# Performance work log

Measured on AMD Instinct MI355X. Metric: run time of the kernel, lower is better.

## Reference

```python
"""Hybrid decoder block with parallel head groups: an S5 diagonal state-space group and a gated DeltaNet group.

Inputs:
  x : (BATCH, SEQ, D_MODEL) float32 residual stream
  p : (DEPTH, BATCH, SEQ, PLE_DIM) float32 per-layer input embeddings
  plus all learned parameters (stacked over DEPTH).
Output:
  (BATCH, SEQ, D_MODEL) float32, after the final RMSNorm.

Per layer: h += W_out [S5(u_s) * silu(z_s) ; GDN(q,k,v) * silu(z_d)] with all branch inputs taken
from one combined input projection of RMSNorm(h); then h += sigmoid(h W_g) * RMSNorm(p[i] W_p).
"""
import math
import jax, jax.numpy as jnp
from jax import lax

D_MODEL = 1024
BATCH = 16
SEQ = 2048
DEPTH = 1

D_MIX = D_MODEL
D_SSM = D_MIX // 2
D_DN = D_MIX - D_SSM
SSM_GROUP = 16
SSM_GROUPS = D_SSM // SSM_GROUP
SSM_STATE = 64
DN_HEAD_DIM = 128
DN_HEADS = D_DN // DN_HEAD_DIM
DN_CONV = 4
DN_CHUNK = 64
PLE_DIM = 256
NORM_EPS = 1e-6

SPLIT_1 = D_SSM
SPLIT_2 = SPLIT_1 + D_SSM
SPLIT_3 = SPLIT_2 + D_DN
SPLIT_4 = SPLIT_3 + D_DN
SPLIT_5 = SPLIT_4 + D_DN
SPLIT_6 = SPLIT_5 + D_DN
SPLIT_7 = SPLIT_6 + DN_HEADS
D_IN_PROJ = SPLIT_7 + DN_HEADS


def rms_norm(x, g):
    xf = x.astype(jnp.float32)
    y = xf * lax.rsqrt(jnp.mean(xf * xf, axis=-1, keepdims=True) + NORM_EPS)
    return (y * g.astype(jnp.float32)).astype(x.dtype)


def l2_normalize(x):
    return x * lax.rsqrt(jnp.sum(x * x, axis=-1, keepdims=True) + NORM_EPS)


def _complex_linear_combine(earlier, later):
    a1r, a1i, b1r, b1i = earlier
    a2r, a2i, b2r, b2i = later
    ar = a2r * a1r - a2i * a1i
    ai = a2r * a1i + a2i * a1r
    br = a2r * b1r - a2i * b1i + b2r
    bi = a2r * b1i + a2i * b1r + b2i
    return (ar, ai, br, bi)


def s5_branch(u, A_re, A_im, B_re, B_im, C_re, C_im, D, log_dt, w_glu, b_glu):
    """S5 MIMO diagonal SSM per group of 16 channels, ZOH discretisation, then GELU + GLU.
    u: (B, L, D_SSM) -> (B, L, D_SSM) float32"""
    f32 = jnp.float32
    bsz, L, _ = u.shape
    uf = u.astype(f32)
    ug = uf.reshape(bsz, L, SSM_GROUPS, SSM_GROUP)
    dt = jnp.exp(log_dt.astype(f32))[:, None]
    lr = A_re.astype(f32)
    li = A_im.astype(f32)
    mag = jnp.exp(lr * dt)
    ang = li * dt
    ab_r = mag * jnp.cos(ang)
    ab_i = mag * jnp.sin(ang)
    den = lr * lr + li * li
    nr = ab_r - 1.0
    ni = ab_i
    cr = (nr * lr + ni * li) / den
    ci = (ni * lr - nr * li) / den
    Br = B_re.astype(f32)
    Bi = B_im.astype(f32)
    bb_r = cr[..., None] * Br - ci[..., None] * Bi
    bb_i = cr[..., None] * Bi + ci[..., None] * Br
    bu_r = jnp.einsum('gph,blgh->blgp', bb_r, ug)
    bu_i = jnp.einsum('gph,blgh->blgp', bb_i, ug)
    a_r = jnp.broadcast_to(ab_r, (1, L) + ab_r.shape)
    a_i = jnp.broadcast_to(ab_i, (1, L) + ab_i.shape)
    _, _, s_r, s_i = lax.associative_scan(_complex_linear_combine, (a_r, a_i, bu_r, bu_i), axis=1)
    y = (jnp.einsum('ghp,blgp->blgh', C_re.astype(f32), s_r)
         - jnp.einsum('ghp,blgp->blgh', C_im.astype(f32), s_i))
    y = y.reshape(bsz, L, D_SSM) + D.astype(f32) * uf
    y = jax.nn.gelu(y)
    y = y * jax.nn.sigmoid(y @ w_glu.astype(f32) + b_glu.astype(f32))
    return y


def causal_depthwise_conv(x, w):
    K, C = w.shape
    return lax.conv_general_dilated(x, w[:, None, :], window_strides=(1,), padding=((K - 1, 0),),
                                    dimension_numbers=('NWC', 'WIO', 'NWC'), feature_group_count=C)


def chunk_gated_delta_rule(q, k, v, g, beta):
    """q,k: (B,L,H,Dk) (q pre-scaled), v: (B,L,H,Dv), g: log decay (B,L,H), beta: (B,L,H).
    Recurrence S_t = exp(g_t) S_{t-1} (I - beta_t k_t k_t^T) + beta_t k_t v_t^T, o_t = S_t^T q_t."""
    f32 = jnp.float32
    bsz, L, H, Dk = q.shape
    Dv = v.shape[-1]
    C = DN_CHUNK
    N = L // C

    def to_chunks(t):
        return t.reshape(bsz, N, C, H, -1).transpose(0, 1, 3, 2, 4)

    q, k, v = to_chunks(q), to_chunks(k), to_chunks(v)
    g = g.reshape(bsz, N, C, H).transpose(0, 1, 3, 2)
    beta = beta.reshape(bsz, N, C, H).transpose(0, 1, 3, 2)
    g = jnp.cumsum(g, axis=-1)
    causal = jnp.tril(jnp.ones((C, C), dtype=bool))
    strict = jnp.tril(jnp.ones((C, C), dtype=bool), k=-1)
    diff = g[..., :, None] - g[..., None, :]
    decay = jnp.where(causal, jnp.exp(jnp.where(causal, diff, 0.0)), 0.0)
    k_beta = k * beta[..., None]
    v_beta = v * beta[..., None]
    lower = jnp.where(strict, jnp.einsum('bnhid,bnhjd->bnhij', k_beta, k) * decay, 0.0)
    tri = lower + jnp.eye(C, dtype=f32)
    rhs = jnp.concatenate([v_beta, k_beta * jnp.exp(g)[..., None]], axis=-1)
    sol = lax.linalg.triangular_solve(tri, rhs, left_side=True, lower=True, unit_diagonal=True)
    u = sol[..., :Dv]
    w = sol[..., Dv:]
    attn_intra = jnp.where(causal, jnp.einsum('bnhid,bnhjd->bnhij', q, k) * decay, 0.0)

    def step(S, inp):
        q_c, k_c, u_c, w_c, g_c, a_c = inp
        v_new = u_c - jnp.einsum('bhck,bhkv->bhcv', w_c, S)
        o = (jnp.einsum('bhck,bhkv->bhcv', q_c * jnp.exp(g_c)[..., None], S)
             + jnp.einsum('bhij,bhjv->bhiv', a_c, v_new))
        g_last = g_c[..., -1]
        k_dec = k_c * jnp.exp(g_last[..., None] - g_c)[..., None]
        S = S * jnp.exp(g_last)[..., None, None] + jnp.einsum('bhck,bhcv->bhkv', k_dec, v_new)
        return S, o

    xs = tuple(jnp.moveaxis(t, 1, 0) for t in (q, k, u, w, g, attn_intra))
    S0 = jnp.zeros((bsz, H, Dk, Dv), dtype=f32)
    _, o = lax.scan(step, S0, xs)
    o = jnp.moveaxis(o, 0, 1).transpose(0, 1, 3, 2, 4).reshape(bsz, L, H, Dv)
    return o


def gated_deltanet_branch(q, k, v, z, b_raw, a_raw, conv_w, A_log, dt_bias, norm_g):
    """Gated DeltaNet head group. q,k,v,z: (B,L,D_DN); b_raw,a_raw: (B,L,DN_HEADS) -> (B,L,D_DN)"""
    f32 = jnp.float32
    bsz, L, _ = q.shape
    qkv = jnp.concatenate([q, k, v], axis=-1).astype(f32)
    qkv = jax.nn.silu(causal_depthwise_conv(qkv, conv_w.astype(f32)))
    q, k, v = jnp.split(qkv, [D_DN, 2 * D_DN], axis=-1)
    q = l2_normalize(q.reshape(bsz, L, DN_HEADS, DN_HEAD_DIM)) * (DN_HEAD_DIM ** -0.5)
    k = l2_normalize(k.reshape(bsz, L, DN_HEADS, DN_HEAD_DIM))
    v = v.reshape(bsz, L, DN_HEADS, DN_HEAD_DIM)
    beta = jax.nn.sigmoid(b_raw.astype(f32))
    g = -jnp.exp(A_log.astype(f32)) * jax.nn.softplus(a_raw.astype(f32) + dt_bias.astype(f32))
    o = chunk_gated_delta_rule(q, k, v, g, beta)
    zf = z.astype(f32).reshape(bsz, L, DN_HEADS, DN_HEAD_DIM)
    o = rms_norm(o, norm_g) * jax.nn.silu(zf)
    return o.reshape(bsz, L, D_DN)


def setup_inputs(seed: int = 0) -> dict:
    key = jax.random.key(seed)
    ks = jax.random.split(key, 24)
    f32 = jnp.float32
    nrm = lambda k, s, sc: jax.random.normal(k, s, f32) * sc
    x = jax.random.normal(ks[0], (BATCH, SEQ, D_MODEL), f32)
    p = jax.random.normal(ks[1], (DEPTH, BATCH, SEQ, PLE_DIM), f32)
    norm_mix_g = 1.0 + nrm(ks[2], (DEPTH, D_MODEL), 0.02)
    w_in = nrm(ks[3], (DEPTH, D_MODEL, D_IN_PROJ), D_MODEL ** -0.5)
    n_idx = jnp.arange(SSM_STATE, dtype=f32)
    ssm_A_re = -0.5 + nrm(ks[4], (DEPTH, SSM_GROUPS, SSM_STATE), 0.01)
    ssm_A_im = math.pi * n_idx + nrm(ks[5], (DEPTH, SSM_GROUPS, SSM_STATE), 0.01)
    ssm_B_re = nrm(ks[6], (DEPTH, SSM_GROUPS, SSM_STATE, SSM_GROUP), (2 * SSM_GROUP) ** -0.5)
    ssm_B_im = nrm(ks[7], (DEPTH, SSM_GROUPS, SSM_STATE, SSM_GROUP), (2 * SSM_GROUP) ** -0.5)
    ssm_C_re = nrm(ks[8], (DEPTH, SSM_GROUPS, SSM_GROUP, SSM_STATE), SSM_STATE ** -0.5)
    ssm_C_im = nrm(ks[9], (DEPTH, SSM_GROUPS, SSM_GROUP, SSM_STATE), SSM_STATE ** -0.5)
    ssm_D = nrm(ks[10], (DEPTH, D_SSM), 1.0)
    ssm_log_dt = jax.random.uniform(ks[11], (DEPTH, SSM_GROUPS), f32, math.log(1e-3), math.log(1e-1))
    ssm_w_glu = nrm(ks[12], (DEPTH, D_SSM, D_SSM), D_SSM ** -0.5)
    ssm_b_glu = nrm(ks[13], (DEPTH, D_SSM), 0.01)
    dn_conv_w = nrm(ks[14], (DEPTH, DN_CONV, 3 * D_DN), DN_CONV ** -0.5)
    dn_A_log = jnp.log(jax.random.uniform(ks[15], (DEPTH, DN_HEADS), f32, 1.0, 16.0))
    dt0 = jnp.exp(jax.random.uniform(ks[16], (DEPTH, DN_HEADS), f32, math.log(1e-3), math.log(1e-1)))
    dn_dt_bias = dt0 + jnp.log(-jnp.expm1(-dt0))
    dn_norm_g = 1.0 + nrm(ks[17], (DEPTH, DN_HEAD_DIM), 0.02)
    w_out = nrm(ks[18], (DEPTH, D_MIX, D_MODEL), D_MIX ** -0.5)
    w_ple_proj = nrm(ks[19], (DEPTH, PLE_DIM, D_MODEL), PLE_DIM ** -0.5)
    ple_norm_g = 1.0 + nrm(ks[20], (DEPTH, D_MODEL), 0.02)
    w_ple_gate = nrm(ks[21], (DEPTH, D_MODEL, D_MODEL), D_MODEL ** -0.5)
    final_norm_g = 1.0 + nrm(ks[22], (D_MODEL,), 0.02)
    return {"x": x, "p": p, "norm_mix_g": norm_mix_g, "w_in": w_in,
            "ssm_A_re": ssm_A_re, "ssm_A_im": ssm_A_im, "ssm_B_re": ssm_B_re, "ssm_B_im": ssm_B_im,
            "ssm_C_re": ssm_C_re, "ssm_C_im": ssm_C_im, "ssm_D": ssm_D, "ssm_log_dt": ssm_log_dt,
            "ssm_w_glu": ssm_w_glu, "ssm_b_glu": ssm_b_glu,
            "dn_conv_w": dn_conv_w, "dn_A_log": dn_A_log, "dn_dt_bias": dn_dt_bias, "dn_norm_g": dn_norm_g,
            "w_out": w_out, "w_ple_proj": w_ple_proj, "ple_norm_g": ple_norm_g, "w_ple_gate": w_ple_gate,
            "final_norm_g": final_norm_g}


def reference(x, p, norm_mix_g, w_in, ssm_A_re, ssm_A_im, ssm_B_re, ssm_B_im, ssm_C_re, ssm_C_im,
              ssm_D, ssm_log_dt, ssm_w_glu, ssm_b_glu, dn_conv_w, dn_A_log, dn_dt_bias, dn_norm_g,
              w_out, w_ple_proj, ple_norm_g, w_ple_gate, final_norm_g):
    h = x
    for i in range(DEPTH):
        a = rms_norm(h, norm_mix_g[i])
        proj = a @ w_in[i]
        u_s, z_s, q, k, v, z_d, b_raw, a_raw = jnp.split(
            proj, [SPLIT_1, SPLIT_2, SPLIT_3, SPLIT_4, SPLIT_5, SPLIT_6, SPLIT_7], axis=-1)
        y_s = s5_branch(u_s, ssm_A_re[i], ssm_A_im[i], ssm_B_re[i], ssm_B_im[i], ssm_C_re[i],
                        ssm_C_im[i], ssm_D[i], ssm_log_dt[i], ssm_w_glu[i], ssm_b_glu[i])
        y_s = y_s * jax.nn.silu(z_s.astype(jnp.float32))
        y_d = gated_deltanet_branch(q, k, v, z_d, b_raw, a_raw, dn_conv_w[i], dn_A_log[i],
                                    dn_dt_bias[i], dn_norm_g[i])
        mix = jnp.concatenate([y_s, y_d], axis=-1).astype(h.dtype) @ w_out[i]
        h = h + mix
        e = rms_norm(p[i] @ w_ple_proj[i], ple_norm_g[i])
        h = h + jax.nn.sigmoid(h @ w_ple_gate[i]) * e
    return rms_norm(h, final_norm_g)
```

## Files before the change

### kernel.hip

```cpp
#include <hip/hip_runtime.h>
#include <hip/hip_cooperative_groups.h>
#include <cstdio>
namespace cg = cooperative_groups;

#ifndef REP0
#define REP0 1
#endif
#ifndef REP1
#define REP1 1
#endif
#ifndef REP2
#define REP2 1
#endif
#ifndef REP3
#define REP3 1
#endif
#ifndef REP4
#define REP4 1
#endif
#ifndef MULTI_LAUNCH
#define MULTI_LAUNCH 0
#endif

typedef _Float16 h16;
// ... 145 lines not shown
      if (d == 0) KTAB[(size_t)(g * 33) * 256 + tid] = (h16)0.f;
    }
    {
      const int i = 31 - d;
#pragma unroll
      for (int r = 0; r < 4; ++r) {
        int idx = tid + 256 * r, pp = idx >> 4, hp = idx & 15;
        float2 W = sW[pp];
        float br = sBr[pp * 16 + hp], bi = sBi[pp * 16 + hp];
        float wbr = W.x * br - W.y * bi, wbi = W.x * bi + W.y * br;
        ETAB[((size_t)g * 128 + pp) * 512 + i * 16 + hp] = (h16)wbr;
        ETAB[((size_t)g * 128 + 64 + pp) * 512 + i * 16 + hp] = (h16)wbi;
      }
    }
  }
  if (d >= 1) {
    const int j = d - 1;
#pragma unroll
    for (int r = 0; r < 4; ++r) {
      int idx = tid + 256 * r, h = idx >> 6, pp = idx & 63;
      float2 Ap = sAp[pp];
      float cr = sCr[h * 65 + pp], ci = sCi[h * 65 + pp];
      float re = cr * Ap.x - ci * Ap.y, im = cr * Ap.y + ci * Ap.x;
      FTAB[((size_t)g * 512 + j * 16 + h) * 128 + pp] = (h16)re;
      FTAB[((size_t)g * 512 + j * 16 + h) * 128 + 64 + pp] = (h16)(-im);
    }
  }
  __syncthreads();
}

__device__ void phase0(const Params& p, unsigned char* smem) {
  const int bid = blockIdx.x, nb = gridDim.x, tid = threadIdx.x, wid = tid >> 6, lane = tid & 63;
  float* tile = (float*)smem;
  for (int t = bid; t < 1440; t += nb) {
    if (t < 800) transpose_w(p.in[I_WIN], 1024, 3080, 3200, (h16*)(p.ws + OFF_WIN), t, tile);
    else if (t < 864) transpose_w(p.in[I_WGLU], 512, 512, 512, (h16*)(p.ws + OFF_WGLU), t - 800, tile);
    else if (t < 1120) transpose_w(p.in[I_WOUT], 1024, 1024, 1024, (h16*)(p.ws + OFF_WOUT), t - 864, tile);
    else if (t < 1184) transpose_w(p.in[I_WPP], 256, 1024, 1024, (h16*)(p.ws + OFF_WPP), t - 1120, tile);
    else transpose_w(p.in[I_WGATE], 1024, 1024, 1024, (h16*)(p.ws + OFF_WGATE), t - 1184, tile);
  }
  for (int it = bid; it < 32 * 33; it += nb) ssm_table_item(p, it / 33, it % 33, (float*)smem);
  {
    h16* A0 = (h16*)((unsigned char*)p.out + OUT_OFF_A0);
    const float* x = p.in[I_X];
    const float4* g4 = (const float4*)p.in[I_NMG];
    for (int row = bid * 4 + wid; row < T_TOK; row += nb * 4) {
      const float4* xr = (const float4*)(x + (size_t)row * 1024);
      float4 v[4];
      float ss = 0.f;
#pragma unroll
      for (int i = 0; i < 4; ++i) {
        v[i] = xr[lane + i * 64];
        ss += v[i].x * v[i].x + v[i].y * v[i].y + v[i].z * v[i].z + v[i].w * v[i].w;
      }
      ss = wave_sum(ss);
      float rstd = rsqrtf(ss * (1.f / 1024.f) + 1e-6f);
#pragma unroll
      for (int i = 0; i < 4; ++i) {
        float4 g = g4[lane + i * 64];
        h16x4 o;
        o[0] = (h16)(v[i].x * rstd * g.x); o[1] = (h16)(v[i].y * rstd * g.y);
        o[2] = (h16)(v[i].z * rstd * g.z); o[3] = (h16)(v[i].w * rstd * g.w);
        *(h16x4*)(A0 + (size_t)row * 1024 + (lane + i * 64) * 4) = o;
      }
    }
  }
  {
    h16* PB = (h16*)(p.ws + OFF_PB);
    const float4* p4 = (const float4*)p.in[I_P];
    const size_t n4 = (size_t)T_TOK * 256 / 4;
    for (size_t i = (size_t)bid * 256 + tid; i < n4; i += (size_t)nb * 256) {
      float4 v = p4[i];
      h16x4 o;
      o[0] = (h16)v.x; o[1] = (h16)v.y; o[2] = (h16)v.z; o[3] = (h16)v.w;
      *(h16x4*)(PB + i * 4) = o;
    }
  }
}

enum { EPI_PROJ = 0, EPI_GLU, EPI_PLE, EPI_OUT, EPI_GATE };

template <int EPI>
__device__ __forceinline__ void gemm_tile(const Params& p, const h16* __restrict__ A, int lda, const h16* __restrict__ Bt, int ldb,
                                          int K, int brow, int bcol, unsigned char* smem) {
  const int tid = threadIdx.x, wid = tid >> 6, lane = tid & 63, wr = wid >> 1, wc = wid & 1, fr = lane & 15, fq = lane >> 4;
  f32x4 acc[4][4];
#pragma unroll
  for (int m = 0; m < 4; ++m)
#pragma unroll
    for (int n = 0; n < 4; ++n) acc[m][n] = f32x4{0.f, 0.f, 0.f, 0.f};
  const int nk = K / 64;
  const h16* ga[4]; const h16* gb[4];
#pragma unroll
  for (int i = 0; i < 4; ++i) {
    const int L = tid + 256 * i, row = L >> 3, cs = (L & 7) ^ (row & 7);
    ga[i] = A + (size_t)(brow + row) * lda + cs * 8;
    gb[i] = Bt + (size_t)(bcol + row) * ldb + cs * 8;
  }
#define GEMM_STAGE(t_, buf_) do { \
    unsigned char* sa_ = smem + (buf_) * 32768 + tid * 16; \
    _Pragma("unroll") for (int i_ = 0; i_ < 4; ++i_) { \
      __builtin_amdgcn_global_load_lds((const unsigned*)(ga[i_] + (t_) * 64), (unsigned*)(sa_ + i_ * 4096), 16, 0, 0); \
      __builtin_amdgcn_global_load_lds((const unsigned*)(gb[i_] + (t_) * 64), (unsigned*)(sa_ + 16384 + i_ * 4096), 16, 0, 0); \
    } \
  } while (0)
  GEMM_STAGE(0, 0);
  for (int t = 0; t < nk; ++t) {
    asm volatile("s_waitcnt vmcnt(0)" ::: "memory");
    __syncthreads();
    if (t + 1 < nk) GEMM_STAGE(t + 1, (t + 1) & 1);
    const unsigned char* SA = smem + (t & 1) * 32768;
    const unsigned char* SB = SA + 16384;
#pragma unroll
    for (int kk = 0; kk < 2; ++kk) {
      h16x8 af[4], bf[4];
      const int pos = ((kk * 4 + fq) ^ (fr & 7)) << 4;
#pragma unroll
      for (int m = 0; m < 4; ++m) {
        af[m] = *(const h16x8*)(SA + (wr * 64 + m * 16 + fr) * 128 + pos);
        bf[m] = *(const h16x8*)(SB + (wc * 64 + m * 16 + fr) * 128 + pos);
      }
#pragma unroll
      for (int m = 0; m < 4; ++m)
#pragma unroll
        for (int n = 0; n < 4; ++n) acc[m][n] = MFMA(af[m], bf[n], acc[m][n]);
    }
  }
#undef GEMM_STAGE
  __syncthreads();
  float* CT = (float*)smem;
#pragma unroll
  for (int m = 0; m < 4; ++m)
#pragma unroll
    for (int n = 0; n < 4; ++n)
#pragma unroll
      for (int j = 0; j < 4; ++j) CT[(wr * 64 + m * 16 + fq * 4 + j) * 132 + wc * 64 + n * 16 + fr] = acc[m][n][j];
  __syncthreads();
  const int c4 = tid & 31;
#pragma unroll 2
  for (int it = 0; it < 16; ++it) {
    const int rl = it * 8 + (tid >> 5);
    const size_t row = (size_t)brow + rl;
    const int col = bcol + c4 * 4;
    const float4 v = *(const float4*)(CT + rl * 132 + c4 * 4);
    if constexpr (EPI == EPI_PROJ) {
      if (bcol < 3072) {
        h16x4 o; o[0] = (h16)v.x; o[1] = (h16)v.y; o[2] = (h16)v.z; o[3] = (h16)v.w;
        *(h16x4*)((h16*)(p.ws + OFF_PROJ) + row * LDP + col) = o;
      } else if (c4 < 2) {
        *(float4*)((float*)(p.ws + OFF_AB) + row * 8 + c4 * 4) = v;
      }
    } else if constexpr (EPI == EPI_GLU) {
      const h16x4 y = *(const h16x4*)((const h16*)((unsigned char*)p.out + OUT_OFF_YPRE) + row * 512 + col);
      const h16x4 z = *(const h16x4*)((const h16*)(p.ws + OFF_PROJ) + row * LDP + 512 + col);
      const float4 bb = *(const float4*)(p.in[I_BGLU] + col);
      h16x4 o;
      o[0] = (h16)((float)y[0] * sigmoidf_(v.x + bb.x) * siluf_((float)z[0]));
      o[1] = (h16)((float)y[1] * sigmoidf_(v.y + bb.y) * siluf_((float)z[1]));
      o[2] = (h16)((float)y[2] * sigmoidf_(v.z + bb.z) * siluf_((float)z[2]));
      o[3] = (h16)((float)y[3] * sigmoidf_(v.w + bb.w) * siluf_((float)z[3]));
      *(h16x4*)((h16*)(p.ws + OFF_MIXIN) + row * 1024 + col) = o;
    } else if constexpr (EPI == EPI_PLE) {
      h16x4 o; o[0] = (h16)v.x; o[1] = (h16)v.y; o[2] = (h16)v.z; o[3] = (h16)v.w;
      *(h16x4*)((h16*)(p.ws + OFF_EH) + row * 1024 + col) = o;
      float s = v.x * v.x + v.y * v.y + v.z * v.z + v.w * v.w;
      s = sum16(s); s += __shfl_xor(s, 16);
      if (c4 == 0) ((float*)(p.ws + OFF_EPART))[row * 8 + (bcol >> 7)] = s;
    } else if constexpr (EPI == EPI_OUT) {
      const float4 xv = *(const float4*)(p.in[I_X] + row * 1024 + col);
      float4 hv; hv.x = xv.x + v.x; hv.y = xv.y + v.y; hv.z = xv.z + v.z; hv.w = xv.w + v.w;
      h16x4 o; o[0] = (h16)hv.x; o[1] = (h16)hv.y; o[2] = (h16)hv.z; o[3] = (h16)hv.w;
      *(h16x4*)((h16*)(p.ws + OFF_PROJ) + row * 1024 + col) = o;
    } else if constexpr (EPI == EPI_GATE) {
      const float4 e0 = *(const float4*)((const float*)(p.ws + OFF_EPART) + row * 8);
      const float4 e1 = *(const float4*)((const float*)(p.ws + OFF_EPART) + row * 8 + 4);
      const float rs = rsqrtf((e0.x + e0.y + e0.z + e0.w + e1.x + e1.y + e1.z + e1.w) * (1.f / 1024.f) + 1e-6f);
      const h16x4 eh = *(const h16x4*)((const h16*)(p.ws + OFF_EH) + row * 1024 + col);
      const float4 pg = *(const float4*)(p.in[I_PLEG] + col);
      const h16x4 hb = *(const h16x4*)((const h16*)(p.ws + OFF_PROJ) + row * 1024 + col);
      float4 hv;
      hv.x = (float)hb[0] + sigmoidf_(v.x) * ((float)eh[0] * rs * pg.x);
      hv.y = (float)hb[1] + sigmoidf_(v.y) * ((float)eh[1] * rs * pg.y);
      hv.z = (float)hb[2] + sigmoidf_(v.z) * ((float)eh[2] * rs * pg.z);
      hv.w = (float)hb[3] + sigmoidf_(v.w) * ((float)eh[3] * rs * pg.w);
      {
        h16x4 o; o[0] = (h16)hv.x; o[1] = (h16)hv.y; o[2] = (h16)hv.z; o[3] = (h16)hv.w;
        *(h16x4*)((h16*)(p.ws + OFF_MIXIN) + row * 1024 + col) = o;
      }
      float s = hv.x * hv.x + hv.y * hv.y + hv.z * hv.z + hv.w * hv.w;
      s = sum16(s); s += __shfl_xor(s, 16);
      if (c4 == 0) ((float*)(p.ws + OFF_OPART))[row * 8 + (bcol >> 7)] = s;
    }
  }
  __syncthreads();
}

__device__ void ssm_item(const Params& p, int b, int g, unsigned char* smem) {
  float* LOCAL = (float*)smem;
  h16* SPREV = (h16*)(smem + 33792);
  h16* KT = (h16*)(smem + 51200);
  int tid_ = threadIdx.x;
  asm volatile("" : "+v"(tid_));
  const int tid = tid_, w = tid >> 6, lane = tid & 63, fr = lane & 15, fq = lane >> 4;
  const h16* PROJ = (const h16*)(p.ws + OFF_PROJ);
  const h16* Eg = (const h16*)(p.ws + OFF_ETAB) + (size_t)g * 128 * 512;
  const h16* Kg = (const h16*)(p.ws + OFF_KTAB) + (size_t)g * 33 * 256;
  const h16* Fg = (const h16*)(p.ws + OFF_FTAB) + (size_t)g * 512 * 128;
  const float* ALPOW = (const float*)(p.ws + OFF_ALPOW);
  h16* YPRE = (h16*)((unsigned char*)p.out + OUT_OFF_YPRE);
  const int nchunk = w * 16 + fr;
  const size_t tok0 = (size_t)b * SEQ + (size_t)nchunk * 32;
  for (int idx = tid; idx < 33 * 256 / 8; idx += 256) *(h16x8*)(KT + idx * 8) = *(const h16x8*)(Kg + idx * 8);
  h16x8 uf[16];
#pragma unroll
  for (int ks = 0; ks < 16; ++ks) {
    const int i = 2 * ks + (fq >> 1);
    uf[ks] = *(const h16x8*)(PROJ + (tok0 + i) * LDP + g * 16 + (fq & 1) * 8);
  }
  {
    h16x8 ea[8];
#pragma unroll
    for (int ks = 0; ks < 8; ++ks) ea[ks] = *(const h16x8*)(Eg + (size_t)fr * 512 + ks * 32 + fq * 8);
    f32x4 acc = {0.f, 0.f, 0.f, 0.f};
#pragma unroll 1
    for (int it = 0; it < 16; ++it) {
      const int mt = it >> 1, hf = it & 1;
      const int itn = it < 15 ? it + 1 : 15;
      h16x8 en[8];
#pragma unroll
      for (int ks = 0; ks < 8; ++ks) en[ks] = *(const h16x8*)(Eg + (size_t)((itn >> 1) * 16 + fr) * 512 + ((itn & 1) * 8 + ks) * 32 + fq * 8);
      if (hf == 0) {
#pragma unroll
        for (int ks = 0; ks < 8; ++ks) acc = MFMA(ea[ks], uf[ks], acc);
      } else {
#pragma unroll
        for (int ks = 0; ks < 8; ++ks) acc = MFMA(ea[ks], uf[8 + ks], acc);
        *(f32x4*)(LOCAL + nchunk * 132 + mt * 16 + fq * 4) = acc;
        acc = f32x4{0.f, 0.f, 0.f, 0.f};
      }
#pragma unroll
      for (int ks = 0; ks < 8; ++ks) ea[ks] = en[ks];
    }
  }
  __syncthreads();
  if (tid < 64) {
    const int pp = tid;
    const float ar = ALPOW[(g * 64 + pp) * 2], ai = ALPOW[(g * 64 + pp) * 2 + 1];
    float sr = 0.f, si = 0.f;
#pragma unroll 4
    for (int c = 0; c < 64; ++c) {
      SPREV[c * 136 + pp] = (h16)sr;
      SPREV[c * 136 + 64 + pp] = (h16)si;
      float lr = LOCAL[c * 132 + pp], li = LOCAL[c * 132 + 64 + pp];
      float nr = ar * sr - ai * si + lr;
      float ni = ar * si + ai * sr + li;
      sr = nr; si = ni;
    }
  }
  __syncthreads();
  h16x8 sf[4];
#pragma unroll
  for (int ks = 0; ks < 4; ++ks) sf[ks] = *(const h16x8*)(SPREV + nchunk * 136 + ks * 32 + fq * 8);
  const float4 Dv = *(const float4*)(p.in[I_D] + g * 16 + fq * 4);
  h16x8 fa[4];
#pragma unroll
  for (int ks = 0; ks < 4; ++ks) fa[ks] = *(const h16x8*)(Fg + (size_t)fr * 128 + ks * 32 + fq * 8);
  h16x4 u4 = *(const h16x4*)(PROJ + tok0 * LDP + g * 16 + fq * 4);
#pragma unroll 1
  for (int j = 0; j < 32; ++j) {
    const int jn = j < 31 ? j + 1 : 31;
    h16x8 fn[4];
#pragma unroll
    for (int ks = 0; ks < 4; ++ks) fn[ks] = *(const h16x8*)(Fg + (size_t)(jn * 16 + fr) * 128 + ks * 32 + fq * 8);
    const h16x4 un = *(const h16x4*)(PROJ + (tok0 + jn) * LDP + g * 16 + fq * 4);
    f32x4 acc = {0.f, 0.f, 0.f, 0.f};
#pragma unroll
    for (int ks = 0; ks < 16; ++ks) {
      if (2 * ks <= j) {
        const int dd = j - 2 * ks - (fq >> 1) + 1;
        h16x8 a = *(const h16x8*)(KT + dd * 256 + fr * 16 + (fq & 1) * 8);
        acc = MFMA(a, uf[ks], acc);
      }
    }
#pragma unroll
    for (int ks = 0; ks < 4; ++ks) acc = MFMA(fa[ks], sf[ks], acc);
    const size_t tok = tok0 + j;
    h16x4 o;
    o[0] = (h16)gelu_tanh(acc[0] + Dv.x * (float)u4[0]);
    o[1] = (h16)gelu_tanh(acc[1] + Dv.y * (float)u4[1]);
    o[2] = (h16)gelu_tanh(acc[2] + Dv.z * (float)u4[2]);
    o[3] = (h16)gelu_tanh(acc[3] + Dv.w * (float)u4[3]);
    *(h16x4*)(YPRE + tok * 512 + g * 16 + fq * 4) = o;
#pragma unroll
    for (int ks = 0; ks < 4; ++ks) fa[ks] = fn[ks];
    u4 = un;
  }
  __syncthreads();
}

__device__ void gdn_pre_item(const Params& p, int item, unsigned char* smem) {
  h16* QH = (h16*)smem;
  h16* KH = (h16*)(smem + 17408);
  h16* VH = (h16*)(smem + 34816);
  float* LT = (float*)(smem + 52224);
  float* sG = (float*)(smem + 69632);
  float* sBeta = (float*)(smem + 69888);
  float* sEG = (float*)(smem + 70144);
  float* sBG = (float*)(smem + 70400);
  float* sEL = (float*)(smem + 70656);
  int tid_ = threadIdx.x;
  asm volatile("" : "+v"(tid_));
  const int tid = tid_, w = tid >> 6, lane = tid & 63, fr = lane & 15, fq = lane >> 4;
  const int c = item & 31, h = (item >> 5) & 3, b = item >> 7;
  const h16* PROJ = (const h16*)(p.ws + OFF_PROJ);
  const float* AB = (const float*)(p.ws + OFF_AB);
  const float* convw = p.in[I_CONVW];
  h16* WPi = (h16*)(p.ws + OFF_WP) + (size_t)item * 64 * 128;
  h16* QGPi = (h16*)(p.ws + OFF_QGP) + (size_t)item * 64 * 128;
  h16* KDTi = (h16*)(p.ws + OFF_KDT) + (size_t)item * 128 * 64;
  h16* UTi = (h16*)(p.ws + OFF_UT) + (size_t)item * 128 * 64;
  h16* ATPi = (h16*)(p.ws + OFF_ATP) + (size_t)item * 64 * 64;
  h16* ZTi = (h16*)((unsigned char*)p.out + OUT_OFF_ZT) + (size_t)item * 128 * 64;
  float* DL = (float*)(p.ws + OFF_DL);
  {
    const int ch0 = (tid & 15) * 8, t0 = (tid >> 4) * 4;
#pragma unroll 1
    for (int sec = 0; sec < 3; ++sec) {
      const int colbase = 1024 + sec * 512 + h * 128 + ch0;
      h16x8 xr[7];
#pragma unroll
      for (int i = 0; i < 7; ++i) {
        const int ts = c * 64 + t0 - 3 + i;
        h16x8 z8 = {(h16)0.f, (h16)0.f, (h16)0.f, (h16)0.f, (h16)0.f, (h16)0.f, (h16)0.f, (h16)0.f};
        xr[i] = (ts >= 0) ? *(const h16x8*)(PROJ + ((size_t)b * SEQ + ts) * LDP + colbase) : z8;
      }
      float4 wv[4][2];
#pragma unroll
      for (int jj = 0; jj < 4; ++jj) {
        wv[jj][0] = *(const float4*)(convw + jj * 1536 + sec * 512 + h * 128 + ch0);
        wv[jj][1] = *(const float4*)(convw + jj * 1536 + sec * 512 + h * 128 + ch0 + 4);
      }
      h16* dst = (sec == 0 ? QH : (sec == 1 ? KH : VH));
#pragma unroll
      for (int tt = 0; tt < 4; ++tt) {
        float a[8];
#pragma unroll
        for (int e = 0; e < 8; ++e) a[e] = 0.f;
#pragma unroll
        for (int jj = 0; jj < 4; ++jj) {
          const h16x8 xv = xr[tt + jj];
          a[0] += wv[jj][0].x * (float)xv[0]; a[1] += wv[jj][0].y * (float)xv[1]; a[2] += wv[jj][0].z * (float)xv[2]; a[3] += wv[jj][0].w * (float)xv[3];
          a[4] += wv[jj][1].x * (float)xv[4]; a[5] += wv[jj][1].y * (float)xv[5]; a[6] += wv[jj][1].z * (float)xv[6]; a[7] += wv[jj][1].w * (float)xv[7];
        }
        float ss = 0.f;
#pragma unroll
        for (int e = 0; e < 8; ++e) { a[e] = siluf_(a[e]); ss += a[e] * a[e]; }
        float scale = 1.f;
        if (sec < 2) {
          ss = sum16(ss);
          scale = rsqrtf(ss + 1e-6f) * (sec == 0 ? 0.08838834764831845f : 1.f);
        }
        h16x8 o;
#pragma unroll
        for (int e = 0; e < 8; ++e) o[e] = (h16)(a[e] * scale);
        *(h16x8*)(dst + (t0 + tt) * 136 + ch0) = o;
      }
    }
  }
  if (tid < 64) {
    const size_t tok = (size_t)b * SEQ + c * 64 + tid;
    float braw = AB[tok * 8 + h], araw = AB[tok * 8 + 4 + h];
    float beta = 1.f / (1.f + expf(-braw));
    float xx = araw + p.in[I_DTB][h];
    float sp = xx > 20.f ? xx : log1pf(expf(xx));
    float gg = -expf(p.in[I_ALOG][h]) * sp;
#pragma unroll
    for (int o = 1; o < 64; o <<= 1) {
      float v = __shfl_up(gg, o);
      if (lane >= o) gg += v;
    }
    sG[tid] = gg;
    sBeta[tid] = beta;
    const float eg = expf(gg);
    sEG[tid] = eg;
    sBG[tid] = beta * eg;
    sEL[tid] = expf(__shfl(gg, 63) - gg);
  }
  __syncthreads();
  {
    h16x8 ak[4], aq[4];
#pragma unroll
    for (int ks = 0; ks < 4; ++ks) {
      ak[ks] = *(const h16x8*)(KH + (w * 16 + fr) * 136 + ks * 32 + fq * 8);
      aq[ks] = *(const h16x8*)(QH + (w * 16 + fr) * 136 + ks * 32 + fq * 8);
    }
#pragma unroll
    for (int jt = 0; jt < 4; ++jt) {
      const int j = jt * 16 + fr;
      const int pj = perm_pos(j);
      if (jt <= w) {
        f32x4 kk = {0.f, 0.f, 0.f, 0.f}, qk = {0.f, 0.f, 0.f, 0.f};
#pragma unroll
        for (int ks = 0; ks < 4; ++ks) {
          h16x8 bk = *(const h16x8*)(KH + (jt * 16 + fr) * 136 + ks * 32 + fq * 8);
          kk = MFMA(ak[ks], bk, kk);
          qk = MFMA(aq[ks], bk, qk);
        }
        const float Gj = sG[j];
        f32x4 lt;
#pragma unroll
        for (int r = 0; r < 4; ++r) {
          const int i = w * 16 + 4 * fq + r;
          const float e = (i >= j) ? __expf(sG[i] - Gj) : 0.f;
          lt[r] = (i > j) ? sBeta[i] * kk[r] * e : 0.f;
          ATPi[i * 64 + (((pj >> 3) ^ (i & 7)) << 3) + (pj & 7)] = (h16)(qk[r] * e);
        }
        *(f32x4*)(LT + j * 68 + w * 16 + 4 * fq) = lt;
      } else {
#pragma unroll
        for (int r = 0; r < 4; ++r) {
          const int i = w * 16 + 4 * fq + r;
          ATPi[i * 64 + (((pj >> 3) ^ (i & 7)) << 3) + (pj & 7)] = (h16)0.f;
        }
      }
    }
  }
  __syncthreads();
  v2f r2[32];
  if (tid < 128) {
#pragma unroll
    for (int t = 0; t < 32; ++t) {
      r2[t][0] = (float)VH[(2 * t) * 136 + tid] * sBeta[2 * t];
      r2[t][1] = (float)VH[(2 * t + 1) * 136 + tid] * sBeta[2 * t + 1];
    }
  } else {
#pragma unroll
    for (int t = 0; t < 32; ++t) {
      r2[t][0] = (float)KH[(2 * t) * 136 + (tid - 128)] * sBG[2 * t];
      r2[t][1] = (float)KH[(2 * t + 1) * 136 + (tid - 128)] * sBG[2 * t + 1];
    }
  }
#pragma unroll
  for (int j = 0; j < 63; ++j) {
    const float xj = r2[j >> 1][j & 1];
    const v2f xx = {xj, xj};
#pragma unroll
    for (int i4 = (j + 1) / 4; i4 < 16; ++i4) {
      const f32x4 l = *(const f32x4*)(LT + j * 68 + i4 * 4);
      const v2f l0 = {l[0], l[1]}, l1 = {l[2], l[3]};
      if (i4 * 4 > j) r2[2 * i4] -= l0 * xx;
      else { if (i4 * 4 + 0 > j) r2[2 * i4][0] -= l[0] * xj; if (i4 * 4 + 1 > j) r2[2 * i4][1] -= l[1] * xj; }
      if (i4 * 4 + 2 > j) r2[2 * i4 + 1] -= l1 * xx;
      else { if (i4 * 4 + 3 > j) r2[2 * i4 + 1][1] -= l[3] * xj; }
    }
    __builtin_amdgcn_sched_barrier(0);
  }
  if (tid < 128) {
#pragma unroll
    for (int t8 = 0; t8 < 8; ++t8) {
      h16x8 v;
#pragma unroll
      for (int e = 0; e < 8; ++e) v[e] = (h16)r2[(t8 * 8 + e) >> 1][e & 1];
      *(h16x8*)(UTi + (size_t)tid * 64 + t8 * 8) = v;
    }
  }
  __syncthreads();
  if (tid >= 128) {
    const int pos = perm_pos(tid - 128);
#pragma unroll
    for (int t = 0; t < 64; ++t) VH[t * 136 + pos] = (h16)r2[t >> 1][t & 1];
  }
  __syncthreads();
  for (int rr = 0; rr < 4; ++rr) {
    const int idx = tid + 256 * rr, row = idx >> 4, seg = idx & 15;
    *(h16x8*)(WPi + row * 128 + ((seg ^ (row & 15)) << 3)) = *(const h16x8*)(VH + row * 136 + seg * 8);
  }
  {
    const int dv = tid & 127, th = tid >> 7;
    const float gdv = p.in[I_DNG][dv];
    const h16* zp = PROJ + ((size_t)b * SEQ + c * 64 + th * 32) * LDP + 2560 + h * 128 + dv;
    h16 zv[32];
#pragma unroll
    for (int t = 0; t < 32; ++t) zv[t] = zp[(size_t)t * LDP];
#pragma unroll
    for (int t8 = 0; t8 < 4; ++t8) {
      h16x8 v;
#pragma unroll
      for (int e = 0; e < 8; ++e) v[e] = (h16)(siluf_((float)zv[t8 * 8 + e]) * gdv);
      *(h16x8*)(ZTi + (size_t)dv * 64 + th * 32 + t8 * 8) = v;
    }
  }
#pragma unroll 2
  for (int rr = 0; rr < 4; ++rr) {
    const int idx = tid + 256 * rr, t = idx >> 4, cpos = idx & 15, ks = cpos >> 2, q = cpos & 3;
    const h16x4 lo = *(const h16x4*)(QH + t * 136 + ks * 32 + 4 * q);
    const h16x4 hi = *(const h16x4*)(QH + t * 136 + ks * 32 + 16 + 4 * q);
    const float sc = sEG[t];
    h16x8 o;
#pragma unroll
    for (int e = 0; e < 4; ++e) { o[e] = (h16)((float)lo[e] * sc); o[4 + e] = (h16)((float)hi[e] * sc); }
    *(h16x8*)(QGPi + t * 128 + ((cpos ^ (t & 15)) << 3)) = o;
  }
#pragma unroll 2
  for (int rr = 0; rr < 4; ++rr) {
    const int idx = tid + 256 * rr, dk = idx >> 3, cpos = idx & 7, k2 = cpos >> 2, q = cpos & 3;
    h16x8 o;
#pragma unroll
    for (int e = 0; e < 8; ++e) {
      const int t = k2 * 32 + (e < 4 ? 4 * q + e : 16 + 4 * q + (e - 4));
      o[e] = (h16)((float)KH[t * 136 + dk] * sEL[t]);
    }
    *(h16x8*)(KDTi + dk * 64 + ((cpos ^ (dk & 7)) << 3)) = o;
  }
  const float Glast = sG[63];
  if (tid == 0) DL[item] = expf(Glast);
  __syncthreads();
}

template <int NB>
__device__ __forceinline__ void glds_copy(const h16* __restrict__ g, unsigned char* l) {
#pragma unroll
  for (int i = 0; i < NB / 4096; ++i) {
    const int off = threadIdx.x * 16 + i * 4096;
    __builtin_amdgcn_global_load_lds((const unsigned*)((const unsigned char*)g + off), (unsigned*)(l + off), 16, 0, 0);
  }
}
#define RAW_BARRIER() do { asm volatile("s_waitcnt lgkmcnt(0)" ::: "memory"); __builtin_amdgcn_s_barrier(); asm volatile("" ::: "memory"); } while (0)

__device__ void gdn_chain(const Params& p, int bh, unsigned char* smem) {
  const int tid = threadIdx.x, w = tid >> 6, lane = tid & 63, fr = lane & 15, fq = lane >> 4;
  const float* DL = (const float*)(p.ws + OFF_DL);
  const h16* WPb = (const h16*)(p.ws + OFF_WP) + (size_t)bh * 32 * 64 * 128;
  const h16* KDTb = (const h16*)(p.ws + OFF_KDT) + (size_t)bh * 32 * 128 * 64;
  h16* UTb = (h16*)(p.ws + OFF_UT) + (size_t)bh * 32 * 128 * 64;
  h16* SFb = (h16*)((unsigned char*)p.out + OUT_OFF_SF) + (size_t)bh * 32 * 128 * 128;
  f32x4 S[8][2];
#pragma unroll
  for (int i = 0; i < 8; ++i) { S[i][0] = f32x4{0.f, 0.f, 0.f, 0.f}; S[i][1] = f32x4{0.f, 0.f, 0.f, 0.f}; }
  h16x4 uR[4][2];
  const int uoff = (w * 32 + fr) * 64 + fq * 4;
  glds_copy<16384>(WPb, smem); glds_copy<16384>(KDTb, smem + 16384);
#pragma unroll
  for (int mt = 0; mt < 4; ++mt)
#pragma unroll
    for (int nt = 0; nt < 2; ++nt) uR[mt][nt] = *(const h16x4*)(UTb + uoff + nt * 1024 + mt * 16);
  float dl = DL[bh * 32];
  asm volatile("s_waitcnt vmcnt(0)" ::: "memory");
  RAW_BARRIER();
  for (int c = 0; c < 32; ++c) {
    const int cn = (c + 1 < 32) ? c + 1 : 31;
    const unsigned char* LW = smem + (c & 1) * 32768;
    const unsigned char* LK = LW + 16384;
    unsigned char* LWn = smem + ((c + 1) & 1) * 32768;
    f32x4 uf[4][2];
#pragma unroll
    for (int mt = 0; mt < 4; ++mt)
#pragma unroll
      for (int nt = 0; nt < 2; ++nt)
#pragma unroll
        for (int r = 0; r < 4; ++r) uf[mt][nt][r] = (float)uR[mt][nt][r];
    const float dlc = dl;
    asm volatile("" ::: "memory");
    h16x8 sfr[4][2];
#pragma unroll
    for (int ks = 0; ks < 4; ++ks) { sfr[ks][0] = pack8(S[2 * ks][0], S[2 * ks + 1][0]); sfr[ks][1] = pack8(S[2 * ks][1], S[2 * ks + 1][1]); }
#pragma unroll
    for (int ks = 0; ks < 4; ++ks)
#pragma unroll
      for (int nt = 0; nt < 2; ++nt)
        *(h16x8*)(SFb + ((size_t)(c * 4 + ks) * 8 + w * 2 + nt) * 512 + lane * 8) = sfr[ks][nt];
    glds_copy<16384>(WPb + (size_t)cn * 64 * 128, LWn);
    glds_copy<16384>(KDTb + (size_t)cn * 128 * 64, LWn + 16384);
#pragma unroll
    for (int mt = 0; mt < 4; ++mt)
#pragma unroll
      for (int nt = 0; nt < 2; ++nt)
        uR[mt][nt] = *(const h16x4*)(UTb + (size_t)cn * 128 * 64 + uoff + nt * 1024 + mt * 16);
    dl = DL[bh * 32 + cn];
    asm volatile("" ::: "memory");
    f32x4 vn[4][2];
#pragma unroll
    for (int mt = 0; mt < 4; ++mt) { vn[mt][0] = f32x4{0.f, 0.f, 0.f, 0.f}; vn[mt][1] = vn[mt][0]; }
#pragma unroll
    for (int ks = 0; ks < 4; ++ks)
#pragma unroll
      for (int mt = 0; mt < 4; ++mt) {
        h16x8 aw = *(const h16x8*)(LW + (mt * 16 + fr) * 256 + (((ks * 4 + fq) ^ fr) << 4));
        vn[mt][0] = MFMA(aw, sfr[ks][0], vn[mt][0]);
        vn[mt][1] = MFMA(aw, sfr[ks][1], vn[mt][1]);
      }
#pragma unroll
    for (int mt = 0; mt < 4; ++mt)
#pragma unroll
      for (int r = 0; r < 4; ++r) { vn[mt][0][r] = uf[mt][0][r] - vn[mt][0][r]; vn[mt][1][r] = uf[mt][1][r] - vn[mt][1][r]; }
    h16x8 vfr[2][2];
#pragma unroll
    for (int k2 = 0; k2 < 2; ++k2) { vfr[k2][0] = pack8(vn[2 * k2][0], vn[2 * k2 + 1][0]); vfr[k2][1] = pack8(vn[2 * k2][1], vn[2 * k2 + 1][1]); }
    if (c + 1 < 32) {
#pragma unroll
      for (int k2 = 0; k2 < 2; ++k2)
#pragma unroll
        for (int nt = 0; nt < 2; ++nt)
          *(h16x8*)(UTb + (size_t)c * 128 * 64 + ((size_t)k2 * 8 + w * 2 + nt) * 512 + lane * 8) = vfr[k2][nt];
    }
#pragma unroll
    for (int dkt = 0; dkt < 8; ++dkt) {
      f32x4 s0 = S[dkt][0], s1 = S[dkt][1];
#pragma unroll
      for (int r = 0; r < 4; ++r) { s0[r] *= dlc; s1[r] *= dlc; }
#pragma unroll
      for (int k2 = 0; k2 < 2; ++k2) {
        h16x8 ak = *(const h16x8*)(LK + (dkt * 16 + fr) * 128 + (((k2 * 4 + fq) ^ (fr & 7)) << 4));
        s0 = MFMA(ak, vfr[k2][0], s0);
        s1 = MFMA(ak, vfr[k2][1], s1);
      }
      S[dkt][0] = s0; S[dkt][1] = s1;
    }
    asm volatile("s_waitcnt vmcnt(0)" ::: "memory");
    RAW_BARRIER();
    if (c + 1 == 32) {
#pragma unroll
      for (int k2 = 0; k2 < 2; ++k2)
#pragma unroll
        for (int nt = 0; nt < 2; ++nt)
          *(h16x8*)(UTb + (size_t)c * 128 * 64 + ((size_t)k2 * 8 + w * 2 + nt) * 512 + lane * 8) = vfr[k2][nt];
    }
  }
  asm volatile("s_waitcnt vmcnt(0)" ::: "memory");
  __syncthreads();
}

__device__ void gdn_out_item(const Params& p, int item, unsigned char* smem) {
  unsigned char* LQ = smem;
  unsigned char* LA = smem + 16384;
  float* red = (float*)(smem + 24576);
  const int tid = threadIdx.x, w = tid >> 6, lane = tid & 63, fr = lane & 15, fq = lane >> 4;
  const int c = item & 31, h = (item >> 5) & 3, b = item >> 7;
  h16* MIXIN = (h16*)(p.ws + OFF_MIXIN);
  const h16* QGPi = (const h16*)(p.ws + OFF_QGP) + (size_t)item * 64 * 128;
  const h16* ATPi = (const h16*)(p.ws + OFF_ATP) + (size_t)item * 64 * 64;
  const h16* VFi = (const h16*)(p.ws + OFF_UT) + (size_t)item * 128 * 64;
  const h16* SFi = (const h16*)((unsigned char*)p.out + OUT_OFF_SF) + (size_t)item * 128 * 128;
  const h16* ZTi = (const h16*)((unsigned char*)p.out + OUT_OFF_ZT) + (size_t)item * 128 * 64;
  glds_copy<16384>(QGPi, LQ); glds_copy<8192>(ATPi, LA);
  h16x8 sfr[4][2], vfr[2][2];
#pragma unroll
  for (int ks = 0; ks < 4; ++ks)
#pragma unroll
    for (int nt = 0; nt < 2; ++nt) sfr[ks][nt] = *(const h16x8*)(SFi + ((size_t)ks * 8 + w * 2 + nt) * 512 + lane * 8);
#pragma unroll
  for (int k2 = 0; k2 < 2; ++k2)
#pragma unroll
    for (int nt = 0; nt < 2; ++nt) vfr[k2][nt] = *(const h16x8*)(VFi + ((size_t)k2 * 8 + w * 2 + nt) * 512 + lane * 8);
  h16x4 zR[4][2];
#pragma unroll
  for (int mt = 0; mt < 4; ++mt)
#pragma unroll
    for (int nt = 0; nt < 2; ++nt) zR[mt][nt] = *(const h16x4*)(ZTi + (size_t)(w * 32 + nt * 16 + fr) * 64 + mt * 16 + fq * 4);
  asm volatile("s_waitcnt vmcnt(0)" ::: "memory");
  __syncthreads();
  f32x4 o[4][2];
#pragma unroll
  for (int mt = 0; mt < 4; ++mt) {
    f32x4 o0 = {0.f, 0.f, 0.f, 0.f}, o1 = {0.f, 0.f, 0.f, 0.f};
#pragma unroll
    for (int ks = 0; ks < 4; ++ks) {
      h16x8 aq = *(const h16x8*)(LQ + (mt * 16 + fr) * 256 + (((ks * 4 + fq) ^ fr) << 4));
      o0 = MFMA(aq, sfr[ks][0], o0);
      o1 = MFMA(aq, sfr[ks][1], o1);
    }
#pragma unroll
    for (int k2 = 0; k2 < 2; ++k2) {
      h16x8 aa = *(const h16x8*)(LA + (mt * 16 + fr) * 128 + (((k2 * 4 + fq) ^ (fr & 7)) << 4));
      o0 = MFMA(aa, vfr[k2][0], o0);
      o1 = MFMA(aa, vfr[k2][1], o1);
    }
    o[mt][0] = o0; o[mt][1] = o1;
  }
#pragma unroll
  for (int mt = 0; mt < 4; ++mt)
#pragma unroll
    for (int r = 0; r < 4; ++r) {
      float s = o[mt][0][r] * o[mt][0][r] + o[mt][1][r] * o[mt][1][r];
      s = sum16(s);
      if (fr == 0) red[w * 64 + mt * 16 + 4 * fq + r] = s;
    }
  __syncthreads();
#pragma unroll
  for (int mt = 0; mt < 4; ++mt)
#pragma unroll
    for (int r = 0; r < 4; ++r) {
      const int tl = mt * 16 + 4 * fq + r;
      const float tot = red[tl] + red[64 + tl] + red[128 + tl] + red[192 + tl];
      const float rstd = rsqrtf(tot * (1.f / 128.f) + 1e-6f);
      const size_t tok = (size_t)b * SEQ + c * 64 + tl;
      h16* yp = MIXIN + tok * 1024 + 512 + h * 128 + w * 32 + fr;
      yp[0] = (h16)(o[mt][0][r] * rstd * (float)zR[mt][0][r]);
      yp[16] = (h16)(o[mt][1][r] * rstd * (float)zR[mt][1][r]);
    }
  __syncthreads();
}

#define XB_TMO      128
#define XB_XCNT(j)  (256  + 64 * (j))
#define XB_XSUB(j)  (1280 + 64 * (j))
#define XB_XGEN(j)  (2304 + 64 * (j))
#define XB_TOP      3328
#define XB_TOPGEN   3392
#define XCD_BAR_WORDS 3456
#define XB_SPIN_CAP (1u << 18)
#define LAS __attribute__((address_space(3)))

__device__ __forceinline__ unsigned xb_ld(unsigned* p)              { return __hip_atomic_load(p, __ATOMIC_RELAXED, __HIP_MEMORY_SCOPE_AGENT); }
__device__ __forceinline__ unsigned xb_add(unsigned* p, unsigned v) { return __hip_atomic_fetch_add(p, v, __ATOMIC_RELAXED, __HIP_MEMORY_SCOPE_AGENT); }
__device__ __forceinline__ unsigned xb_xcc_id() { return (unsigned)__builtin_amdgcn_s_getreg((3 << 11) | 20) & 0xFu; }
#define XB_SPIN(cond, bar) do { unsigned _sp = 0; while (cond) { __builtin_amdgcn_s_sleep(1); \
    if ((++_sp & 255u) == 0u) { if (xb_ld(&(bar)[XB_TMO])) break; if (_sp > XB_SPIN_CAP) { atomicAdd(&(bar)[XB_TMO], 1u); break; } } } } while (0)

struct XcdBarrier {
    unsigned* bar; unsigned x;
    volatile LAS unsigned* st;
};

__device__ __forceinline__ XcdBarrier xcd_barrier_post(unsigned* bar, volatile LAS unsigned* st) {
    XcdBarrier b; b.bar = bar; b.x = xb_xcc_id(); b.st = st;
    if (threadIdx.x == 0) (void)xb_add(&bar[XB_XCNT(b.x)], 1u);
    return b;
}
__device__ __forceinline__ void xcd_barrier_complete(unsigned* bar, unsigned x, unsigned& nloc, unsigned& nx) {
    const unsigned G = gridDim.x * gridDim.y * gridDim.z;
    unsigned sum, cnt, mine, sp = 0u;
    for (;;) {
        sum = 0u; cnt = 0u; mine = 0u;
#pragma unroll
        for (unsigned j = 0; j < 16; ++j) { const unsigned c = xb_ld(&bar[XB_XCNT(j)]); sum += c; cnt += (c > 0u) ? 1u : 0u; mine = (j == x) ? c : mine; }
        if (sum == G) break;
        __builtin_amdgcn_s_sleep(1);
        if ((++sp & 255u) == 0u) { if (xb_ld(&bar[XB_TMO])) break; if (sp > XB_SPIN_CAP) { atomicAdd(&bar[XB_TMO], 1u); break; } }
    }
    nloc = mine > 0u ? mine : 1u; nx = cnt > 0u ? cnt : 1u;
}

__device__ __forceinline__ void xcd_barrier(const XcdBarrier& b) {
    asm volatile("s_waitcnt vmcnt(0)" ::: "memory");
    __syncthreads();
    if (threadIdx.x == 0) {
        unsigned* bar = b.bar;
        __builtin_amdgcn_s_waitcnt(0);
        unsigned nloc = b.st[0], nx = b.st[1];
        if (nloc == 0u) { xcd_barrier_complete(bar, b.x, nloc, nx); b.st[0] = nloc; b.st[1] = nx; }
        const unsigned old = xb_add(&bar[XB_XSUB(b.x)], 1u);
        const unsigned gen = old / nloc;
        if (old + 1u == (gen + 1u) * nloc) {
            __builtin_amdgcn_fence(__ATOMIC_RELEASE, "agent");
            asm volatile("s_waitcnt vmcnt(0)" ::: "memory");
            const unsigned og = xb_add(&bar[XB_TOP], 1u);
            const unsigned tg = og / nx;
            if (og + 1u == (tg + 1u) * nx) xb_add(&bar[XB_TOPGEN], 1u);
            else XB_SPIN(xb_ld(&bar[XB_TOPGEN]) == tg, bar);
            __builtin_amdgcn_fence(__ATOMIC_ACQUIRE, "agent");
            xb_add(&bar[XB_XGEN(b.x)], 1u);
            asm volatile("s_waitcnt vmcnt(0)" ::: "memory");
        } else {
            XB_SPIN(xb_ld(&bar[XB_XGEN(b.x)]) == gen, bar);
            __builtin_amdgcn_fence(__ATOMIC_ACQUIRE, "agent");
            asm volatile("s_waitcnt vmcnt(0)" ::: "memory");
        }
    }
    __syncthreads();
}

#ifndef ONLY_PH
#define ONLY_PH -1
// ... 135 lines not shown
```

Baseline: 1.075 ms.

## Replace serial triangular solve in GDN chunk prep with blocked MFMA inversion

The per-chunk 64x64 lower-triangular forward substitution, previously done by each thread as a 63-step scalar loop over fp32 L in LDS, is restructured as a blocked solve. Each wave inverts one 16x16 diagonal block with a small scalar solve. The off-diagonal blocks are stored as fp16 images, and the rest of the substitution runs as a chain of MFMA ops over 16-wide column tiles. This cuts the serial FMA chain and register pressure, but off-diagonal L and the intermediate solutions are now rounded to fp16, which may lose accuracy.

```diff
diff --git a/kernel.hip b/kernel.hip
--- a/kernel.hip
+++ b/kernel.hip
@@ -471,7 +471,9 @@
   h16* QH = (h16*)smem;
   h16* KH = (h16*)(smem + 17408);
   h16* VH = (h16*)(smem + 34816);
-  float* LT = (float*)(smem + 52224);
+  float* Ld = (float*)(smem + 52224);
+  h16* Limg = (h16*)(smem + 56576);
+  h16* Dimg = (h16*)(smem + 60672);
   float* sG = (float*)(smem + 69632);
   float* sBeta = (float*)(smem + 69888);
   float* sEG = (float*)(smem + 70144);
@@ -492,6 +494,10 @@
   h16* ZTi = (h16*)((unsigned char*)p.out + OUT_OFF_ZT) + (size_t)item * 128 * 64;
   float* DL = (float*)(p.ws + OFF_DL);
   {
+    const h16x8 z8 = {(h16)0.f, (h16)0.f, (h16)0.f, (h16)0.f, (h16)0.f, (h16)0.f, (h16)0.f, (h16)0.f};
+    *(h16x8*)(Limg + tid * 8) = z8; *(h16x8*)(Limg + 2048 + tid * 8) = z8;
+  }
+  {
     const int ch0 = (tid & 15) * 8, t0 = (tid >> 4) * 4;
 #pragma unroll 1
     for (int sec = 0; sec < 3; ++sec) {
@@ -584,7 +590,14 @@
           lt[r] = (i > j) ? sBeta[i] * kk[r] * e : 0.f;
           ATPi[i * 64 + (((pj >> 3) ^ (i & 7)) << 3) + (pj & 7)] = (h16)(qk[r] * e);
         }
-        *(f32x4*)(LT + j * 68 + w * 16 + 4 * fq) = lt;
+        if (jt == w) {
+#pragma unroll
+          for (int r = 0; r < 4; ++r) Ld[(w * 16 + 4 * fq + r) * 17 + fr] = lt[r];
+        } else {
+          const int img = (w == 1) ? 0 : (w == 2 ? 1 : (jt < 2 ? 2 : 3));
+#pragma unroll
+          for (int r = 0; r < 4; ++r) Limg[img * 512 + (4 * fq + r) * 32 + (fr >> 2) * 8 + (fr & 3) + 4 * (jt & 1)] = (h16)(-lt[r]);
+        }
       } else {
 #pragma unroll
         for (int r = 0; r < 4; ++r) {
@@ -595,49 +608,68 @@
     }
   }
   __syncthreads();
-  v2f r2[32];
-  if (tid < 128) {
-#pragma unroll
-    for (int t = 0; t < 32; ++t) {
-      r2[t][0] = (float)VH[(2 * t) * 136 + tid] * sBeta[2 * t];
-      r2[t][1] = (float)VH[(2 * t + 1) * 136 + tid] * sBeta[2 * t + 1];
-    }
-  } else {
-#pragma unroll
-    for (int t = 0; t < 32; ++t) {
-      r2[t][0] = (float)KH[(2 * t) * 136 + (tid - 128)] * sBG[2 * t];
-      r2[t][1] = (float)KH[(2 * t + 1) * 136 + (tid - 128)] * sBG[2 * t + 1];
-    }
-  }
-#pragma unroll
-  for (int j = 0; j < 63; ++j) {
-    const float xj = r2[j >> 1][j & 1];
-    const v2f xx = {xj, xj};
-#pragma unroll
-    for (int i4 = (j + 1) / 4; i4 < 16; ++i4) {
-      const f32x4 l = *(const f32x4*)(LT + j * 68 + i4 * 4);
-      const v2f l0 = {l[0], l[1]}, l1 = {l[2], l[3]};
-      if (i4 * 4 > j) r2[2 * i4] -= l0 * xx;
-      else { if (i4 * 4 + 0 > j) r2[2 * i4][0] -= l[0] * xj; if (i4 * 4 + 1 > j) r2[2 * i4][1] -= l[1] * xj; }
-      if (i4 * 4 + 2 > j) r2[2 * i4 + 1] -= l1 * xx;
-      else { if (i4 * 4 + 3 > j) r2[2 * i4 + 1][1] -= l[3] * xj; }
-    }
-    __builtin_amdgcn_sched_barrier(0);
-  }
-  if (tid < 128) {
-#pragma unroll
-    for (int t8 = 0; t8 < 8; ++t8) {
-      h16x8 v;
-#pragma unroll
-      for (int e = 0; e < 8; ++e) v[e] = (h16)r2[(t8 * 8 + e) >> 1][e & 1];
-      *(h16x8*)(UTi + (size_t)tid * 64 + t8 * 8) = v;
-    }
-  }
-  __syncthreads();
-  if (tid >= 128) {
-    const int pos = perm_pos(tid - 128);
-#pragma unroll
-    for (int t = 0; t < 64; ++t) VH[t * 136 + pos] = (h16)r2[t >> 1][t & 1];
+  if (lane < 16) {
+    float y[16];
+#pragma unroll
+    for (int i = 0; i < 16; ++i) {
+      float s = (i == lane) ? 1.f : 0.f;
+#pragma unroll
+      for (int k = 0; k < i; ++k) s -= Ld[(w * 16 + i) * 17 + k] * y[k];
+      y[i] = s;
+    }
+#pragma unroll
+    for (int i = 0; i < 16; ++i) Dimg[w * 512 + i * 32 + (lane >> 2) * 8 + (lane & 3)] = (h16)y[i];
+  }
+  __syncthreads();
+  f32x4 xs[4][4];
+  {
+    const h16* SRC = (w < 2) ? VH : KH;
+    const float* scl = (w < 2) ? sBeta : sBG;
+    const int cbase = (w & 1) * 64;
+    h16x8 dA[4], lA[4];
+#pragma unroll
+    for (int b4 = 0; b4 < 4; ++b4) {
+      dA[b4] = *(const h16x8*)(Dimg + b4 * 512 + fr * 32 + fq * 8);
+      lA[b4] = *(const h16x8*)(Limg + b4 * 512 + fr * 32 + fq * 8);
+    }
+    const f32x4 z4 = {0.f, 0.f, 0.f, 0.f};
+#pragma unroll
+    for (int nt = 0; nt < 4; ++nt) {
+      const int col = cbase + nt * 16 + fr;
+      f32x4 rb[4];
+#pragma unroll
+      for (int b4 = 0; b4 < 4; ++b4)
+#pragma unroll
+        for (int r = 0; r < 4; ++r) rb[b4][r] = (float)SRC[(b4 * 16 + 4 * fq + r) * 136 + col] * scl[b4 * 16 + 4 * fq + r];
+      const f32x4 x0 = MFMA(dA[0], pack8(rb[0], z4), z4);
+      const f32x4 a1 = MFMA(lA[0], pack8(x0, z4), rb[1]);
+      const f32x4 x1 = MFMA(dA[1], pack8(a1, z4), z4);
+      const h16x8 x01 = pack8(x0, x1);
+      const f32x4 a2 = MFMA(lA[1], x01, rb[2]);
+      const f32x4 x2 = MFMA(dA[2], pack8(a2, z4), z4);
+      f32x4 a3 = MFMA(lA[2], x01, rb[3]);
+      a3 = MFMA(lA[3], pack8(x2, z4), a3);
+      const f32x4 x3 = MFMA(dA[3], pack8(a3, z4), z4);
+      xs[nt][0] = x0; xs[nt][1] = x1; xs[nt][2] = x2; xs[nt][3] = x3;
+      if (w < 2) {
+#pragma unroll
+        for (int b4 = 0; b4 < 4; ++b4) {
+          h16x4 o; o[0] = (h16)xs[nt][b4][0]; o[1] = (h16)xs[nt][b4][1]; o[2] = (h16)xs[nt][b4][2]; o[3] = (h16)xs[nt][b4][3];
+          *(h16x4*)(UTi + (size_t)col * 64 + b4 * 16 + 4 * fq) = o;
+        }
+      }
+    }
+  }
+  __syncthreads();
+  if (w >= 2) {
+#pragma unroll
+    for (int nt = 0; nt < 4; ++nt) {
+      const int pos = perm_pos((w & 1) * 64 + nt * 16 + fr);
+#pragma unroll
+      for (int b4 = 0; b4 < 4; ++b4)
+#pragma unroll
+        for (int r = 0; r < 4; ++r) VH[(b4 * 16 + 4 * fq + r) * 136 + pos] = (h16)xs[nt][b4][r];
+    }
   }
   __syncthreads();
   for (int rr = 0; rr < 4; ++rr) {
```

Measured after the change: 1.052 ms. 1.02x faster.
